# Performance work log

Hardware: AMD Instinct MI355X
Metric: run time of the kernel (lower is better)

## Reference

```python
"""Hybrid bidirectional encoder trunk (Hymba-style parallel head groups).

Each layer: RMSNorm -> one combined input projection whose columns are split
between a multi-head latent attention group (low-rank q / kv compression plus a
decoupled shared rotary key, DeepSeek-V3 style) and a grouped-query attention
group (per-head RMS-normalised q/k, 2-D axial rotary over a GRID_W-wide token
grid, Flux / Qwen-Image style). Both groups attend bidirectionally over all
positions, swept in 128-query blocks. Each group output is RMS-normalised, the
two are concatenated and sent through one output projection, then added to the
residual. A squared-ReLU MLP follows (pre-RMSNorm, residual add). 16 learned
meta tokens are prepended before layer 0 and dropped after the final RMSNorm.

Inputs:  x_prompt (BATCH, SEQ, D_MODEL), x_sample (DEC_BATCH, DEC_SEQ, D_MODEL)
Outputs: (y_prompt (BATCH, SEQ, D_MODEL), y_sample (DEC_BATCH, DEC_SEQ, D_MODEL))
"""
import jax, jax.numpy as jnp
from jax import lax
import numpy as np

D_MODEL = 1024
BATCH = 2
SEQ = 16384
DEPTH = 2
DEC_BATCH = 4
DEC_SEQ = 8192

N_META = 16
GRID_W = 64
Q_BLOCK = 128
ROPE_THETA = 10000.0
NORM_EPS = 1e-6

MLA_HEADS = 8
MLA_Q_LORA = 384
MLA_KV_LORA = 256
MLA_NOPE = 64
MLA_ROPE = 32
MLA_V = 64
MLA_QK = MLA_NOPE + MLA_ROPE
MLA_OUT = MLA_HEADS * MLA_V

GQA_HEADS = 8
GQA_KV_HEADS = 2
GQA_GROUP = GQA_HEADS // GQA_KV_HEADS
GQA_HEAD_DIM = 64
GQA_AXIS_DIM = GQA_HEAD_DIM // 2
GQA_OUT = GQA_HEADS * GQA_HEAD_DIM

MIX_WIDTH = MLA_OUT + GQA_OUT
D_FF = 4 * D_MODEL

IN_SIZES = (MLA_Q_LORA, MLA_KV_LORA, MLA_ROPE,
            GQA_HEADS * GQA_HEAD_DIM, GQA_KV_HEADS * GQA_HEAD_DIM, GQA_KV_HEADS * GQA_HEAD_DIM)
IN_COLS = sum(IN_SIZES)
IN_OFFSETS = tuple(int(v) for v in np.cumsum(IN_SIZES)[:-1])


def rms_norm(x, g):
    xf = x.astype(jnp.float32)
    y = xf * lax.rsqrt(jnp.mean(xf * xf, axis=-1, keepdims=True) + NORM_EPS)
    return (y * g.astype(jnp.float32)).astype(x.dtype)


def inv_freq(dim):
    return 1.0 / (ROPE_THETA ** (jnp.arange(0, dim, 2, dtype=jnp.float32) / dim))


def cos_sin(ang):
    a = jnp.concatenate([ang, ang], axis=-1)
    return jnp.cos(a), jnp.sin(a)


def apply_rope(x, cos, sin):
    half = x.shape[-1] // 2
    x1, x2 = x[..., :half], x[..., half:]
    rot = jnp.concatenate([-x2, x1], axis=-1)
    c = cos[None, :, None, :].astype(x.dtype)
    s = sin[None, :, None, :].astype(x.dtype)
    return x * c + rot * s


def apply_axial_rope(x, row_cs, col_cs):
    xr = apply_rope(x[..., :GQA_AXIS_DIM], *row_cs)
    xc = apply_rope(x[..., GQA_AXIS_DIM:], *col_cs)
    return jnp.concatenate([xr, xc], axis=-1)


def block_attention(q, k, v, scale):
    """Bidirectional softmax attention over all keys, 128-query blocks.
    q: (B, L, Hk, G, D); k: (B, L, Hk, D); v: (B, L, Hk, Dv) -> (B, L, Hk, G, Dv).
    The N_META leading meta queries form their own leading block."""
    B, L, Hk, G, D = q.shape
    n = L - N_META
    nb = n // Q_BLOCK

    def attend(qb):
        s = jnp.einsum('bqhgd,bkhd->bhgqk', qb, k).astype(jnp.float32) * scale
        p = jax.nn.softmax(s, axis=-1).astype(v.dtype)
        return jnp.einsum('bhgqk,bkhe->bqhge', p, v)

    o_meta = attend(q[:, :N_META])
    qr = q[:, N_META:].reshape(B, nb, Q_BLOCK, Hk, G, D)
    qr = jnp.moveaxis(qr, 1, 0)
    o_real = lax.map(attend, qr)
    o_real = jnp.moveaxis(o_real, 0, 1).reshape(B, n, Hk, G, v.shape[-1])
    return jnp.concatenate([o_meta, o_real], axis=1)


def encoder_layer(x, mla_cs, row_cs, col_cs, attn_norm_g, w_in, q_a_norm_g, w_q_b,
                  kv_a_norm_g, w_kv_b, gqa_q_norm_g, gqa_k_norm_g, mla_out_norm_g,
                  gqa_out_norm_g, w_out, mlp_norm_g, w_up, w_down):
    B, L, _ = x.shape
    h = rms_norm(x, attn_norm_g)
    proj = h @ w_in
    c_q, c_kv, k_rope, gq, gk, gv = jnp.split(proj, IN_OFFSETS, axis=-1)

    q = (rms_norm(c_q, q_a_norm_g) @ w_q_b).reshape(B, L, MLA_HEADS, MLA_QK)
    q_pe = apply_rope(q[..., MLA_NOPE:], *mla_cs)
    q_mla = jnp.concatenate([q[..., :MLA_NOPE], q_pe], axis=-1)[:, :, :, None, :]
    kv = (rms_norm(c_kv, kv_a_norm_g) @ w_kv_b).reshape(B, L, MLA_HEADS, MLA_NOPE + MLA_V)
    k_nope, v_mla = kv[..., :MLA_NOPE], kv[..., MLA_NOPE:]
    k_pe = apply_rope(k_rope[:, :, None, :], *mla_cs)
    k_mla = jnp.concatenate(
        [k_nope, jnp.broadcast_to(k_pe, (B, L, MLA_HEADS, MLA_ROPE))], axis=-1)
    o_mla = block_attention(q_mla, k_mla, v_mla, MLA_QK ** -0.5).reshape(B, L, MLA_OUT)

    gq = rms_norm(gq.reshape(B, L, GQA_HEADS, GQA_HEAD_DIM), gqa_q_norm_g)
    gk = rms_norm(gk.reshape(B, L, GQA_KV_HEADS, GQA_HEAD_DIM), gqa_k_norm_g)
    gv = gv.reshape(B, L, GQA_KV_HEADS, GQA_HEAD_DIM)
    gq = apply_axial_rope(gq, row_cs, col_cs).reshape(B, L, GQA_KV_HEADS, GQA_GROUP, GQA_HEAD_DIM)
    gk = apply_axial_rope(gk, row_cs, col_cs)
    o_gqa = block_attention(gq, gk, gv, GQA_HEAD_DIM ** -0.5).reshape(B, L, GQA_OUT)

    mixed = jnp.concatenate([rms_norm(o_mla, mla_out_norm_g),
                             rms_norm(o_gqa, gqa_out_norm_g)], axis=-1) @ w_out
    x = x + mixed

    u = rms_norm(x, mlp_norm_g) @ w_up
    return x + jnp.square(jax.nn.relu(u)) @ w_down


def run_trunk(x, meta_tokens, attn_norm_g, w_in, q_a_norm_g, w_q_b, kv_a_norm_g, w_kv_b,
              gqa_q_norm_g, gqa_k_norm_g, mla_out_norm_g, gqa_out_norm_g, w_out,
              mlp_norm_g, w_up, w_down, final_norm_g):
    B, n, _ = x.shape
    L = n + N_META
    meta = jnp.broadcast_to(meta_tokens.astype(x.dtype)[None], (B, N_META, D_MODEL))
    h = jnp.concatenate([meta, x], axis=1)

    pos = jnp.arange(L, dtype=jnp.float32)
    mla_cs = cos_sin(pos[:, None] * inv_freq(MLA_ROPE)[None, :])

    rows_n = n // GRID_W
    t_rows = jnp.repeat(jnp.arange(rows_n, dtype=jnp.float32), GRID_W)
    t_cols = jnp.tile(jnp.arange(GRID_W, dtype=jnp.float32), rows_n)
    zeros = jnp.zeros((N_META,), jnp.float32)
    f_ax = inv_freq(GQA_AXIS_DIM)
    row_cs = cos_sin(jnp.concatenate([zeros, t_rows])[:, None] * f_ax[None, :])
    col_cs = cos_sin(jnp.concatenate([zeros, t_cols])[:, None] * f_ax[None, :])

    for l in range(DEPTH):
        h = encoder_layer(h, mla_cs, row_cs, col_cs, attn_norm_g[l], w_in[l], q_a_norm_g[l],
                          w_q_b[l], kv_a_norm_g[l], w_kv_b[l], gqa_q_norm_g[l],
                          gqa_k_norm_g[l], mla_out_norm_g[l], gqa_out_norm_g[l], w_out[l],
                          mlp_norm_g[l], w_up[l], w_down[l])
    h = rms_norm(h, final_norm_g)
    return h[:, N_META:]


def setup_inputs(seed: int = 0) -> dict:
    key = jax.random.key(seed)
    ks = jax.random.split(key, 20)
    f32 = jnp.float32

    def w(k, shape, fan_in):
        return jax.random.normal(k, shape, f32) * (fan_in ** -0.5)

    def gain(k, shape):
        return 1.0 + 0.1 * jax.random.normal(k, shape, f32)

    return {
        "x_prompt": jax.random.normal(ks[0], (BATCH, SEQ, D_MODEL), f32),
        "x_sample": jax.random.normal(ks[1], (DEC_BATCH, DEC_SEQ, D_MODEL), f32),
        "meta_tokens": jax.random.normal(ks[2], (N_META, D_MODEL), f32),
        "attn_norm_g": gain(ks[3], (DEPTH, D_MODEL)),
        "w_in": w(ks[4], (DEPTH, D_MODEL, IN_COLS), D_MODEL),
        "q_a_norm_g": gain(ks[5], (DEPTH, MLA_Q_LORA)),
        "w_q_b": w(ks[6], (DEPTH, MLA_Q_LORA, MLA_HEADS * MLA_QK), MLA_Q_LORA),
        "kv_a_norm_g": gain(ks[7], (DEPTH, MLA_KV_LORA)),
        "w_kv_b": w(ks[8], (DEPTH, MLA_KV_LORA, MLA_HEADS * (MLA_NOPE + MLA_V)), MLA_KV_LORA),
        "gqa_q_norm_g": gain(ks[9], (DEPTH, GQA_HEAD_DIM)),
        "gqa_k_norm_g": gain(ks[10], (DEPTH, GQA_HEAD_DIM)),
        "mla_out_norm_g": gain(ks[11], (DEPTH, MLA_OUT)),
        "gqa_out_norm_g": gain(ks[12], (DEPTH, GQA_OUT)),
        "w_out": w(ks[13], (DEPTH, MIX_WIDTH, D_MODEL), MIX_WIDTH),
        "mlp_norm_g": gain(ks[14], (DEPTH, D_MODEL)),
        "w_up": w(ks[15], (DEPTH, D_MODEL, D_FF), D_MODEL),
        "w_down": w(ks[16], (DEPTH, D_FF, D_MODEL), D_FF),
        "final_norm_g": gain(ks[17], (D_MODEL,)),
    }


def reference(x_prompt, x_sample, meta_tokens, attn_norm_g, w_in, q_a_norm_g, w_q_b,
              kv_a_norm_g, w_kv_b, gqa_q_norm_g, gqa_k_norm_g, mla_out_norm_g,
              gqa_out_norm_g, w_out, mlp_norm_g, w_up, w_down, final_norm_g):
    y_prompt = run_trunk(x_prompt, meta_tokens, attn_norm_g, w_in, q_a_norm_g, w_q_b,
                         kv_a_norm_g, w_kv_b, gqa_q_norm_g, gqa_k_norm_g, mla_out_norm_g,
                         gqa_out_norm_g, w_out, mlp_norm_g, w_up, w_down, final_norm_g)
    y_sample = run_trunk(x_sample, meta_tokens, attn_norm_g, w_in, q_a_norm_g, w_q_b,
                         kv_a_norm_g, w_kv_b, gqa_q_norm_g, gqa_k_norm_g, mla_out_norm_g,
                         gqa_out_norm_g, w_out, mlp_norm_g, w_up, w_down, final_norm_g)
    return (y_prompt, y_sample)
```

## Files before the change

kernel.hip:

```cpp
#include <hip/hip_runtime.h>
#include <hip/hip_cooperative_groups.h>
#include <stdint.h>
#include <cstdio>
namespace cg = cooperative_groups;

#ifndef PROBE_MASK
#define PROBE_MASK 0
#endif
#ifndef MK_MULTI
#define MK_MULTI 0
#endif

typedef unsigned short u16;
typedef short bf16x8 __attribute__((ext_vector_type(8)));
typedef float f32x16 __attribute__((ext_vector_type(16)));
typedef unsigned u32x4 __attribute__((ext_vector_type(4)));
typedef unsigned u32x2 __attribute__((ext_vector_type(2)));
typedef float f32x2v __attribute__((ext_vector_type(2)));
typedef __bf16 bf16x2v __attribute__((ext_vector_type(2)));
#define DI __device__ __forceinline__
#define WAVE_LDS_FENCE() asm volatile("s_waitcnt lgkmcnt(0)" ::: "memory")
#define MFMA(a, b, c) __builtin_amdgcn_mfma_f32_32x32x16_bf16((a), (b), (c), 0, 0, 0)

constexpr int MPAD = 66304;
constexpr int NTM = 518;
constexpr float EPS = 1e-6f;
constexpr float LOG2E = 1.4426950408889634f;
constexpr float QSCALE_M = 0.10206207261596575f * LOG2E;
constexpr float QSCALE_G = 0.125f * LOG2E;

constexpr size_t SZ_WIN = 1536ull * 1024, SZ_WQB = 768ull * 384, SZ_WKVB = 1024ull * 256, SZ_WOUT = 1024ull * 1024,
                 SZ_WUP = 4096ull * 1024, SZ_WDN = 1024ull * 4096;
constexpr size_t WO_IN = 0, WO_QB = WO_IN + SZ_WIN, WO_KVB = WO_QB + SZ_WQB, WO_OUT = WO_KVB + SZ_WKVB, WO_UP = WO_OUT + SZ_WOUT,
                 WO_DN = WO_UP + SZ_WUP, W_LAYER = WO_DN + SZ_WDN;
constexpr size_t OFF_W = 0;
constexpr size_t OFF_TAB = OFF_W + 2 * W_LAYER * 2;
constexpr size_t OFF_XMETA = OFF_TAB + 16400ull * 16 * 8;
constexpr size_t OFF_SSQ = OFF_XMETA + 96ull * 1024 * 4;
constexpr size_t OFF_CNT = OFF_SSQ + 4ull * MPAD * 4;
constexpr size_t OFF_HN = OFF_CNT + 1024;
constexpr size_t OFF_CQ = OFF_HN + (size_t)MPAD * 1024 * 2;
constexpr size_t OFF_CKV = OFF_CQ + (size_t)MPAD * 384 * 2;
constexpr size_t OFF_KN = OFF_CKV + (size_t)MPAD * 256 * 2;
constexpr size_t OFF_KPE = OFF_KN + (size_t)MPAD * 512 * 2;
constexpr size_t OFF_VMT = OFF_KPE + (size_t)MPAD * 32 * 2;
constexpr size_t OFF_QG = OFF_VMT + (size_t)MPAD * 512 * 2;
constexpr size_t OFF_KG = OFF_QG + (size_t)MPAD * 512 * 2;
constexpr size_t OFF_VGT = OFF_KG + (size_t)MPAD * 128 * 2;
constexpr size_t OFF_END = OFF_VGT + (size_t)MPAD * 128 * 2;
constexpr size_t OFF_U = OFF_CQ;
static_assert(OFF_U + (size_t)259 * 128 * 4096 * 2 <= OFF_END, "U fits");
static_assert(OFF_END <= 536870912ull, "workspace");

struct Params {
  const float* xp; const float* xs; const float* meta;
  const float* attn_g; const float* w_in; const float* qa_g; const float* w_qb; const float* kva_g; const float* w_kvb;
  const float* gq_g; const float* gk_g; const float* mo_g; const float* go_g; const float* w_out; const float* mlp_g;
  const float* w_up; const float* w_dn; const float* fin_g;
  float* out; char* ws;
  int phase_lo, phase_hi, probe, pad_;
};

DI unsigned pack2(float a, float b) { f32x2v f = {a, b}; bf16x2v v = __builtin_convertvector(f, bf16x2v); return __builtin_bit_cast(unsigned, v); }
DI u16 f2bf(float a) { return (u16)(pack2(a, 0.f) & 0xffffu); }
DI void store4(u16* dst, float a, float b, float c, float d) { u32x2 v = {pack2(a, b), pack2(c, d)}; *(u32x2*)dst = v; }
DI int crow(int i, int h) { return (i & 3) + 8 * (i >> 2) + 4 * h; }
DI int swap23(int r) { return (r & 0x13) | ((r & 4) << 1) | ((r & 8) >> 1); }
DI float xhalf(float v) { return __shfl_xor(v, 32); }

DI void decode_tile(int T, int& seq, int& i) {
  if (T < 258) { seq = (T >= 129) ? 1 : 0; i = T - seq * 129; }
  else { int u = T - 258; int q = u / 65; seq = 2 + q; i = u - q * 65; }
}
DI int seq_base(int seq) { return seq < 2 ? seq * 16512 : 33024 + (seq - 2) * 8320; }

DI const float* xrow_src(const Params& p, int g, bool from_input) {
  int T = g >> 7, r = g & 127, seq, i; decode_tile(T, seq, i);
  if (i == 0) {
    if (r < 112) return nullptr;
    return from_input ? p.meta + (size_t)(r - 112) * 1024 : (const float*)(p.ws + OFF_XMETA) + (size_t)(seq * 16 + r - 112) * 1024;
  }
  int j = (i - 1) * 128 + r;
  if (seq < 2) { size_t row = (size_t)seq * 16384 + j; return from_input ? p.xp + row * 1024 : p.out + row * 1024; }
  size_t row = (size_t)(seq - 2) * 8192 + j;
  return from_input ? p.xs + row * 1024 : p.out + (32768 + row) * 1024;
}
DI float* xrow_dst(const Params& p, int g) {
  int T = g >> 7, r = g & 127, seq, i; decode_tile(T, seq, i);
  if (i == 0) {
    if (r < 112) return nullptr;
    return (float*)(p.ws + OFF_XMETA) + (size_t)(seq * 16 + r - 112) * 1024;
  }
  int j = (i - 1) * 128 + r;
  if (seq < 2) { size_t row = (size_t)seq * 16384 + j; return p.out + row * 1024; }
  size_t row = (size_t)(seq - 2) * 8192 + j;
  return p.out + (32768 + row) * 1024;
}

DI int mapcol(int kind, int n) {
  if (kind == 1) { if (n < 640) return n; if (n < 1408) return n + 32; if (n < 1440) return 640 + (n - 1408); return -1; }
  if (kind == 2) { if (n < 512) return (n >> 6) * 96 + (n & 63); int m = n - 512; return (m >> 5) * 96 + 64 + (m & 31); }
  if (kind == 3) { if (n < 512) return (n >> 6) * 128 + (n & 63); int m = n - 512; return (m >> 6) * 128 + 64 + (m & 63); }
  return n;
}
DI void prep_weight(const float* __restrict__ src, int Nsrc, u16* __restrict__ dst, int Nout, int K, const float* gA, const float* gB,
                    int ksplit, int kind, int gtid, int gthreads) {
  const int total = Nout * (K >> 3);
  for (int u = gtid; u < total; u += gthreads) {
    const int n = u % Nout, kc = u / Nout;
    const int col = mapcol(kind, n);
    const int k = kc * 8;
    float v[8];
#pragma unroll
    for (int j = 0; j < 8; ++j) {
      float x = 0.f;
      if (col >= 0) {
        x = src[(size_t)(k + j) * Nsrc + col];
        if (gA) x *= (k + j < ksplit) ? gA[k + j] : gB[k + j - ksplit];
      }
      v[j] = x;
    }
    u32x4 o = {pack2(v[0], v[1]), pack2(v[2], v[3]), pack2(v[4], v[5]), pack2(v[6], v[7])};
    *(u32x4*)(dst + (size_t)n * K + k) = o;
  }
}

DI void phase_prep(const Params& p, int tid) {
  const int gtid = blockIdx.x * 256 + tid, gthreads = gridDim.x * 256;
  u16* W = (u16*)(p.ws + OFF_W);
  for (int l = 0; l < 2; ++l) {
    u16* Wl = W + (size_t)l * W_LAYER;
    prep_weight(p.w_in + (size_t)l * 1024 * 1440, 1440, Wl + WO_IN, 1536, 1024, nullptr, nullptr, 0, 1, gtid, gthreads);
    prep_weight(p.w_qb + (size_t)l * 384 * 768, 768, Wl + WO_QB, 768, 384, p.qa_g + l * 384, p.qa_g + l * 384, 384, 2, gtid, gthreads);
    prep_weight(p.w_kvb + (size_t)l * 256 * 1024, 1024, Wl + WO_KVB, 1024, 256, p.kva_g + l * 256, p.kva_g + l * 256, 256, 3, gtid, gthreads);
    prep_weight(p.w_out + (size_t)l * 1024 * 1024, 1024, Wl + WO_OUT, 1024, 1024, p.mo_g + l * 512, p.go_g + l * 512, 512, 0, gtid, gthreads);
    prep_weight(p.w_up + (size_t)l * 1024 * 4096, 4096, Wl + WO_UP, 4096, 1024, nullptr, nullptr, 0, 0, gtid, gthreads);
    prep_weight(p.w_dn + (size_t)l * 4096 * 1024, 1024, Wl + WO_DN, 1024, 4096, nullptr, nullptr, 0, 0, gtid, gthreads);
  }
  float2* tab = (float2*)(p.ws + OFF_TAB);
  for (int u = gtid; u < 16400 * 16; u += gthreads) {
    const int pos = u >> 4, f = u & 15;
    const float invf = 1.0f / powf(10000.0f, (float)(2 * f) / 32.0f);
    const float ang = (float)pos * invf;
    const double rev = (double)ang * 0.15915494309189535;
    const double fr = rev - rint(rev);
    const float x = (float)(2.0 * fr);
    tab[u] = make_float2(cospif(x), sinpif(x));
  }
  float* xm = (float*)(p.ws + OFF_XMETA);
  for (int u = gtid; u < 96 * 1024; u += gthreads) xm[u] = p.meta[u & 16383];
  int* cnt = (int*)(p.ws + OFF_CNT);
  if (gtid < 64) cnt[gtid] = 0;
}

DI void phase_norm(const Params& p, const float* __restrict__ gain, bool from_input, bool zero_ssq, int tid) {
  const int lane = tid & 63;
  const int gw = blockIdx.x * 4 + (tid >> 6), nw = gridDim.x * 4;
  u16* HN = (u16*)(p.ws + OFF_HN);
  float* ssq = (float*)(p.ws + OFF_SSQ);
  for (int g = gw; g < MPAD; g += nw) {
    const float* xr = xrow_src(p, g, from_input);
    u16* hr = HN + (size_t)g * 1024;
    if (!xr) {
      u32x4 z = {0u, 0u, 0u, 0u};
      *(u32x4*)(hr + lane * 16) = z;
      *(u32x4*)(hr + lane * 16 + 8) = z;
    } else {
      float4 v[4];
#pragma unroll
      for (int q = 0; q < 4; ++q) v[q] = ((const float4*)xr)[lane + 64 * q];
      float ss = 0.f;
#pragma unroll
      for (int q = 0; q < 4; ++q) ss += v[q].x * v[q].x + v[q].y * v[q].y + v[q].z * v[q].z + v[q].w * v[q].w;
#pragma unroll
      for (int o = 32; o >= 1; o >>= 1) ss += __shfl_xor(ss, o);
      const float rstd = rsqrtf(ss * (1.0f / 1024.0f) + EPS);
#pragma unroll
      for (int q = 0; q < 4; ++q) {
        const float4 gg = ((const float4*)gain)[lane + 64 * q];
        store4(hr + 4 * (lane + 64 * q), v[q].x * rstd * gg.x, v[q].y * rstd * gg.y, v[q].z * rstd * gg.z, v[q].w * rstd * gg.w);
      }
    }
    if (zero_ssq && lane < 4) ssq[(size_t)lane * MPAD + g] = 0.f;
  }
}

DI void phase_final(const Params& p, int tid) {
  const int lane = tid & 63;
  const int gw = blockIdx.x * 4 + (tid >> 6), nw = gridDim.x * 4;
  for (int g = gw; g < MPAD; g += nw) {
    if (((g >> 7) == 0) || ((g >> 7) == 129) || ((g >> 7) >= 258 && ((g >> 7) - 258) % 65 == 0)) continue;
    float* xr = xrow_dst(p, g);
    float4 v[4];
#pragma unroll
    for (int q = 0; q < 4; ++q) v[q] = ((const float4*)xr)[lane + 64 * q];
    float ss = 0.f;
#pragma unroll
    for (int q = 0; q < 4; ++q) ss += v[q].x * v[q].x + v[q].y * v[q].y + v[q].z * v[q].z + v[q].w * v[q].w;
#pragma unroll
    for (int o = 32; o >= 1; o >>= 1) ss += __shfl_xor(ss, o);
    const float rstd = rsqrtf(ss * (1.0f / 1024.0f) + EPS);
#pragma unroll
    for (int q = 0; q < 4; ++q) {
      const float4 gg = ((const float4*)p.fin_g)[lane + 64 * q];
      float4 o = make_float4(v[q].x * rstd * gg.x, v[q].y * rstd * gg.y, v[q].z * rstd * gg.z, v[q].w * rstd * gg.w);
      ((float4*)xr)[lane + 64 * q] = o;
    }
  }
}

constexpr int GP = 72;
struct APLin { const u16* A; int lda; DI const u16* ptr(int row, int k0) const { return A + (size_t)row * lda + k0; } };
struct APMix { const u16* QM; const u16* QG;
  DI const u16* ptr(int row, int k0) const { return k0 < 512 ? QM + (size_t)row * 768 + (k0 >> 6) * 96 : QG + (size_t)row * 512 + (k0 - 512); } };

template <bool MIDK, class AP, class EPI>
DI void gemm_tile(const AP& ap, const u16* __restrict__ W, int ldw, int K, int m0, int n0, const EPI& epi, char* smem, float r0, float r1, int tid, bool dry) {
  constexpr int SBUF = 2 * 128 * GP;
  u16* sA = (u16*)smem;
  u16* sB = sA + 128 * GP;
  const int lane = tid & 63, wave = tid >> 6, r = lane & 31, h = lane >> 5, wm = wave >> 1, wn = wave & 1;
  const int lrow = tid >> 3, lkc = (tid & 7) * 8;
  u32x4 ra0[4], rb0[4], ra1[4], rb1[4];
  f32x16 acc[2][2];
#pragma unroll
  for (int a = 0; a < 2; ++a)
#pragma unroll
    for (int b = 0; b < 2; ++b)
#pragma unroll
      for (int i = 0; i < 16; ++i) acc[a][b][i] = 0.f;
  const int nk = K >> 6;
#define GLOADQ(RA, RB, KT, q) do { const int k0_ = (KT) << 6; \
    RA[q] = *(const u32x4*)(ap.ptr(m0 + lrow + 32 * (q), k0_) + lkc); RB[q] = *(const u32x4*)(W + (size_t)(n0 + lrow + 32 * (q)) * ldw + k0_ + lkc); } while (0)
#define GLOAD(RA, RB, KT) do { GLOADQ(RA, RB, KT, 0); GLOADQ(RA, RB, KT, 1); GLOADQ(RA, RB, KT, 2); GLOADQ(RA, RB, KT, 3); } while (0)
#define SSTOREQ(RA, RB, ST, q) do { \
    *(u32x4*)(sA + (ST) * SBUF + (lrow + 32 * (q)) * GP + lkc) = RA[q]; *(u32x4*)(sB + (ST) * SBUF + (lrow + 32 * (q)) * GP + lkc) = RB[q]; } while (0)
#define SSTORE(RA, RB, ST) do { SSTOREQ(RA, RB, ST, 0); SSTOREQ(RA, RB, ST, 1); SSTOREQ(RA, RB, ST, 2); SSTOREQ(RA, RB, ST, 3); } while (0)
#define FLOAD(F, ST, ks) do { _Pragma("unroll") for (int a = 0; a < 2; ++a) { \
    F[a] = *(const bf16x8*)(sB + (ST) * SBUF + (wn * 64 + a * 32 + r) * GP + (ks) * 16 + h * 8); \
    F[2 + a] = *(const bf16x8*)(sA + (ST) * SBUF + (wm * 64 + a * 32 + r) * GP + (ks) * 16 + h * 8); } } while (0)
#define FMMA(F) do { _Pragma("unroll") for (int a = 0; a < 2; ++a) _Pragma("unroll") for (int b = 0; b < 2; ++b) acc[a][b] = MFMA(F[a], F[2 + b], acc[a][b]); } while (0)
  bf16x8 f0[4], f1[4];
  GLOAD(ra0, rb0, 0);
  GLOAD(ra1, rb1, 1);
  __syncthreads();
  SSTORE(ra0, rb0, 0);
  if (nk > 2) GLOAD(ra0, rb0, 2);
  __syncthreads();
  for (int kt = 0; kt < nk; kt += 2) {
    const bool l3 = kt + 3 < nk, s2 = kt + 2 < nk, l4 = kt + 4 < nk;
    FLOAD(f0, 0, 0); FLOAD(f1, 0, 1);
    FMMA(f0); SSTOREQ(ra1, rb1, 1, 0); if (l3) GLOADQ(ra1, rb1, kt + 3, 0);
    FLOAD(f0, 0, 2);
    FMMA(f1); SSTOREQ(ra1, rb1, 1, 1); if (l3) GLOADQ(ra1, rb1, kt + 3, 1);
    FLOAD(f1, 0, 3);
    FMMA(f0); SSTOREQ(ra1, rb1, 1, 2); if (l3) GLOADQ(ra1, rb1, kt + 3, 2);
    FMMA(f1); SSTOREQ(ra1, rb1, 1, 3); if (l3) GLOADQ(ra1, rb1, kt + 3, 3);
    __syncthreads();
    FLOAD(f0, 1, 0); FLOAD(f1, 1, 1);
    FMMA(f0); if (s2) SSTOREQ(ra0, rb0, 0, 0); if (l4) GLOADQ(ra0, rb0, kt + 4, 0);
    FLOAD(f0, 1, 2);
    FMMA(f1); if (s2) SSTOREQ(ra0, rb0, 0, 1); if (l4) GLOADQ(ra0, rb0, kt + 4, 1);
    FLOAD(f1, 1, 3);
    FMMA(f0); if (s2) SSTOREQ(ra0, rb0, 0, 2); if (l4) GLOADQ(ra0, rb0, kt + 4, 2);
    FMMA(f1); if (s2) SSTOREQ(ra0, rb0, 0, 3); if (l4) GLOADQ(ra0, rb0, kt + 4, 3);
    if (MIDK && kt == 6) {
#pragma unroll
      for (int a = 0; a < 2; ++a)
#pragma unroll
        for (int i = 0; i < 16; ++i) { acc[a][0][i] *= r0; acc[a][1][i] *= r1; }
    }
    __syncthreads();
  }
#undef GLOADQ
#undef SSTOREQ
#undef FLOAD
#undef FMMA
#undef GLOAD
#undef SSTORE
  if (!dry) epi(acc, n0 + wn * 64, m0 + wm * 64, lane, (u16*)smem + wave * 64 * GP);
}

struct ColId { DI int operator()(int ch) const { return ch * 8; } };
struct ColRope { DI int operator()(int ch) const { return (ch >> 2) * 96 + (ch & 3) * 8; } };

template <class COLF>
DI void stage_store(f32x16 (&acc)[2][2], u16* wl, int lane, u16* dst0, size_t pitch, const COLF& colf) {
  const int r = lane & 31, h = lane >> 5;
#pragma unroll
  for (int rb = 0; rb < 2; ++rb)
#pragma unroll
    for (int lb = 0; lb < 2; ++lb)
#pragma unroll
      for (int g4 = 0; g4 < 4; ++g4)
        store4(wl + (lb * 32 + r) * GP + rb * 32 + 8 * g4 + 4 * h, acc[rb][lb][4 * g4], acc[rb][lb][4 * g4 + 1], acc[rb][lb][4 * g4 + 2], acc[rb][lb][4 * g4 + 3]);
  WAVE_LDS_FENCE();
#pragma unroll
  for (int it = 0; it < 8; ++it) {
    const int row = it * 8 + (lane >> 3), ch = lane & 7;
    const u32x4 v = *(const u32x4*)(wl + row * GP + ch * 8);
    *(u32x4*)(dst0 + (size_t)row * pitch + colf(ch)) = v;
  }
  WAVE_LDS_FENCE();
}

DI void rope16(float (&v)[16], const float2* __restrict__ tabrow, int h) {
#pragma unroll
  for (int i = 0; i < 8; ++i) {
    const int f = (i & 3) + 8 * (i >> 2) + 4 * h;
    const float2 cs = tabrow[f];
    const float x1 = v[i], x2 = v[i + 8];
    v[i] = x1 * cs.x - x2 * cs.y;
    v[i + 8] = x2 * cs.x + x1 * cs.y;
  }
}

struct EpiIn {
  u16 *CQ, *CKV, *QG, *KG, *VGT, *KPE; float *ssq_q, *ssq_kv; const float *gq_g, *gk_g; const float2* tab;
  DI void operator()(f32x16 (&acc)[2][2], int nb, int mb, int lane, u16* wl) const {
    const int r = lane & 31, h = lane >> 5;
    int seq, it; decode_tile(mb >> 7, seq, it);
#pragma unroll
    for (int ti = 0; ti < 2; ++ti) {
      const int g = mb + ti * 32 + r, rr = g & 127;
      if (nb < 640) {
        float ss = 0.f;
#pragma unroll
        for (int fi = 0; fi < 2; ++fi)
#pragma unroll
          for (int i = 0; i < 16; ++i) ss += acc[fi][ti][i] * acc[fi][ti][i];
        ss += xhalf(ss);
        if (h == 0) unsafeAtomicAdd((nb < 384 ? ssq_q : ssq_kv) + g, ss);
      } else if (nb < 1280) {
        const bool isq = nb < 1152;
        const float* gg = isq ? gq_g : gk_g;
        float ss = 0.f;
#pragma unroll
        for (int fi = 0; fi < 2; ++fi)
#pragma unroll
          for (int i = 0; i < 16; ++i) ss += acc[fi][ti][i] * acc[fi][ti][i];
        ss += xhalf(ss);
        const float rstd = rsqrtf(ss * (1.0f / 64.0f) + EPS);
        const float osc = isq ? QSCALE_G : 1.0f;
        int prow = 0, pcol = 0;
        if (it > 0) { const int j = (it - 1) * 128 + rr; prow = j >> 6; pcol = j & 63; }
        u16* dst = isq ? QG + (size_t)g * 512 + (nb - 640) : KG + (size_t)g * 128 + (nb - 1152);
#pragma unroll
        for (int fi = 0; fi < 2; ++fi) {
          const int pos = fi == 0 ? prow : pcol;
          float v[16];
#pragma unroll
          for (int i = 0; i < 16; ++i) v[i] = acc[fi][ti][i] * rstd * gg[fi * 32 + crow(i, h)];
          rope16(v, tab + pos * 16, h);
#pragma unroll
          for (int g4 = 0; g4 < 4; ++g4)
            store4(dst + fi * 32 + 8 * g4 + 4 * h, v[4 * g4] * osc, v[4 * g4 + 1] * osc, v[4 * g4 + 2] * osc, v[4 * g4 + 3] * osc);
        }
      } else if (nb < 1408) {
#pragma unroll
        for (int fi = 0; fi < 2; ++fi)
#pragma unroll
          for (int i = 0; i < 16; ++i) VGT[(size_t)(nb - 1280 + fi * 32 + crow(i, h)) * MPAD + g] = f2bf(acc[fi][ti][i]);
      } else if (nb == 1408) {
        int pos = 128 * it + rr - 112; pos = pos < 0 ? 0 : pos;
        float v[16];
#pragma unroll
        for (int i = 0; i < 16; ++i) v[i] = acc[0][ti][i];
        rope16(v, tab + pos * 16, h);
#pragma unroll
        for (int g4 = 0; g4 < 4; ++g4) store4(KPE + (size_t)g * 32 + 8 * g4 + 4 * h, v[4 * g4], v[4 * g4 + 1], v[4 * g4 + 2], v[4 * g4 + 3]);
      }
    }
    if (nb < 384) stage_store(acc, wl, lane, CQ + (size_t)mb * 384 + nb, 384, ColId());
    else if (nb < 640) stage_store(acc, wl, lane, CKV + (size_t)mb * 256 + (nb - 384), 256, ColId());
  }
};

struct EpiQB {
  u16* QM; const float* ssq_q; const float2* tab;
  DI void operator()(f32x16 (&acc)[2][2], int nb, int mb, int lane, u16* wl) const {
    const int r = lane & 31, h = lane >> 5;
    int seq, it; decode_tile(mb >> 7, seq, it);
#pragma unroll
    for (int ti = 0; ti < 2; ++ti) {
      const int g = mb + ti * 32 + r, rr = g & 127;
      const float sc = rsqrtf(ssq_q[g] * (1.0f / 384.0f) + EPS) * QSCALE_M;
      if (nb < 512) {
#pragma unroll
        for (int fi = 0; fi < 2; ++fi)
#pragma unroll
          for (int i = 0; i < 16; ++i) acc[fi][ti][i] *= sc;
      } else {
        int pos = 128 * it + rr - 112; pos = pos < 0 ? 0 : pos;
#pragma unroll
        for (int fi = 0; fi < 2; ++fi) {
          float v[16];
#pragma unroll
          for (int i = 0; i < 16; ++i) v[i] = acc[fi][ti][i] * sc;
          rope16(v, tab + pos * 16, h);
#pragma unroll
          for (int i = 0; i < 16; ++i) acc[fi][ti][i] = v[i];
        }
      }
    }
    if (nb < 512) stage_store(acc, wl, lane, QM + (size_t)mb * 768 + (nb >> 6) * 96, 768, ColId());
    else stage_store(acc, wl, lane, QM + (size_t)mb * 768 + ((nb - 512) >> 5) * 96 + 64, 768, ColRope());
  }
};

struct EpiKVB {
  u16 *KN, *VMT; const float* ssq_kv;
  DI void operator()(f32x16 (&acc)[2][2], int nb, int mb, int lane, u16* wl) const {
    const int r = lane & 31, h = lane >> 5;
#pragma unroll
    for (int ti = 0; ti < 2; ++ti) {
      const int g = mb + ti * 32 + r;
      const float sc = rsqrtf(ssq_kv[g] * (1.0f / 256.0f) + EPS);
      if (nb < 512) {
#pragma unroll
        for (int fi = 0; fi < 2; ++fi)
#pragma unroll
          for (int i = 0; i < 16; ++i) acc[fi][ti][i] *= sc;
      } else {
#pragma unroll
        for (int fi = 0; fi < 2; ++fi)
#pragma unroll
          for (int i = 0; i < 16; ++i) VMT[(size_t)(nb - 512 + fi * 32 + crow(i, h)) * MPAD + g] = f2bf(acc[fi][ti][i] * sc);
      }
    }
    if (nb < 512) stage_store(acc, wl, lane, KN + (size_t)mb * 512 + nb, 512, ColId());
  }
};

DI void res_bases(const Params& p, int mt, bool from_input, const float*& sb, float*& db, int& minrow) {
  int seq, it; decode_tile(mt, seq, it);
  float* xm = (float*)(p.ws + OFF_XMETA);
  if (it == 0) {
    minrow = 112;
    db = xm + ((ptrdiff_t)seq * 16 - 112) * 1024;
    sb = from_input ? p.meta - 112 * 1024 : db;
  } else {
    minrow = 0;
    const size_t row = seq < 2 ? (size_t)seq * 16384 + (size_t)(it - 1) * 128 : 32768 + (size_t)(seq - 2) * 8192 + (size_t)(it - 1) * 128;
    db = p.out + row * 1024;
    sb = from_input ? (seq < 2 ? p.xp + row * 1024 : p.xs + (row - 32768) * 1024) : db;
  }
}

struct EpiRes {
  const float* sb; float* db; int minrow; float fin0, fin1;
  DI void operator()(f32x16 (&acc)[2][2], int nb, int mb, int lane, u16* wl) const {
    const int r = lane & 31, h = lane >> 5, mbl = mb & 127;
    float* wf = (float*)wl;
#pragma unroll
    for (int fi = 0; fi < 2; ++fi) {
#pragma unroll
      for (int ti = 0; ti < 2; ++ti) {
        const float sc = ti == 0 ? fin0 : fin1;
#pragma unroll
        for (int g4 = 0; g4 < 4; ++g4) {
          float4 o = make_float4(acc[fi][ti][4 * g4] * sc, acc[fi][ti][4 * g4 + 1] * sc, acc[fi][ti][4 * g4 + 2] * sc, acc[fi][ti][4 * g4 + 3] * sc);
          *(float4*)(wf + (ti * 32 + r) * 36 + 8 * g4 + 4 * h) = o;
        }
      }
      WAVE_LDS_FENCE();
#pragma unroll
      for (int it = 0; it < 8; ++it) {
        const int row = it * 8 + (lane >> 3), ch = lane & 7;
        const float4 a = *(const float4*)(wf + row * 36 + ch * 4);
        const int trow = mbl + row;
        if (trow >= minrow) {
          const size_t off = (size_t)trow * 1024 + nb + fi * 32 + ch * 4;
          float4 x = *(const float4*)(sb + off);
          x.x += a.x; x.y += a.y; x.z += a.z; x.w += a.w;
          *(float4*)(db + off) = x;
        }
      }
      WAVE_LDS_FENCE();
    }
  }
};

struct EpiUp {
  u16* U0;
  DI void operator()(f32x16 (&acc)[2][2], int nb, int mb, int lane, u16* wl) const {
#pragma unroll
    for (int ti = 0; ti < 2; ++ti)
#pragma unroll
      for (int fi = 0; fi < 2; ++fi)
#pragma unroll
        for (int i = 0; i < 16; ++i) { const float a = fmaxf(acc[fi][ti][i], 0.f); acc[fi][ti][i] = a * a; }
    stage_store(acc, wl, lane, U0 + (size_t)mb * 4096 + nb, 4096, ColId());
  }
};

constexpr float ATT_THR = 8.0f;

template <int DQK>
struct AttnCtx {
  static constexpr int KP = DQK + 8, NKS = DQK / 16, KCH = DQK / 8, NKL = 64 * KCH / 256, KBUF = 64 * KP, VBUF = 64 * GP;
  const u16 *Kb, *KPEb, *Vt; int kpitch, rowk0, nt, tid, r, h, sr;
  u16 *sK, *sV;
  bf16x8 qf[NKS], kone, qm;
  f32x16 o[2];
  float mref, l;
  u32x4 rk[NKL], rv[2];

  int koff[NKL], voff[2];
  DI void init_offs() {
#pragma unroll
    for (int q = 0; q < NKL; ++q) {
      const int c = tid + 256 * q, row = c / KCH, cc = c % KCH;
      koff[q] = (DQK == 96 && cc >= 8) ? row * 32 + (cc - 8) * 8 : row * kpitch + cc * 8;
    }
#pragma unroll
    for (int q = 0; q < 2; ++q) { const int c = tid + 256 * q, dv = c >> 3, kc = c & 7; voff[q] = dv * MPAD + kc * 8; }
  }
  DI void gload_k(int t) {
    const int row0 = rowk0 + t * 64;
    const u16* kt = Kb + (size_t)row0 * kpitch;
    const u16* pt = KPEb + (size_t)row0 * 32;
#pragma unroll
    for (int q = 0; q < NKL; ++q) {
      const int c = tid + 256 * q, cc = c % KCH;
      rk[q] = *(const u32x4*)(((DQK == 96 && cc >= 8) ? pt : kt) + koff[q]);
    }
  }
  DI void gload_v(int t) {
    const u16* vt = Vt + (rowk0 + t * 64);
#pragma unroll
    for (int q = 0; q < 2; ++q) rv[q] = *(const u32x4*)(vt + voff[q]);
  }
  DI void sstore_k(int buf) {
#pragma unroll
    for (int q = 0; q < NKL; ++q) {
      const int c = tid + 256 * q, row = c / KCH, cc = c % KCH;
      *(u32x4*)(sK + buf * KBUF + row * KP + cc * 8) = rk[q];
    }
  }
  DI void sstore_v(int buf) {
#pragma unroll
    for (int q = 0; q < 2; ++q) {
      const int c = tid + 256 * q, dv = c >> 3, kc = c & 7;
      *(u32x4*)(sV + buf * VBUF + dv * GP + kc * 8) = rv[q];
    }
  }
  DI void qk(int buf, f32x16 (&s)[2]) {
    const u16* kb = sK + buf * KBUF + sr * KP + h * 8;
#pragma unroll
    for (int kb2 = 0; kb2 < 2; ++kb2)
#pragma unroll
      for (int i = 0; i < 16; ++i) s[kb2][i] = 0.f;
#pragma unroll
    for (int ks = 0; ks < NKS; ++ks)
#pragma unroll
      for (int kb2 = 0; kb2 < 2; ++kb2) {
        const bf16x8 a = *(const bf16x8*)(kb + kb2 * 32 * KP + ks * 16);
        s[kb2] = MFMA(a, qf[ks], s[kb2]);
      }
    s[0] = MFMA(kone, qm, s[0]);
    s[1] = MFMA(kone, qm, s[1]);
  }
  template <int PAR>
  DI void step(int t, f32x16 (&cur)[2], f32x16 (&nxt)[2]) {
    if (t + 1 < nt) sstore_k(PAR ^ 1);
    if (t > 0) sstore_v(PAR);
    __syncthreads();
    if (t + 1 < nt) qk(PAR ^ 1, nxt);
    float mx = fmaxf(cur[0][0], cur[1][0]);
#pragma unroll
    for (int i = 1; i < 16; ++i) mx = fmaxf(fmaxf(cur[0][i], cur[1][i]), mx);
    if (__builtin_amdgcn_ballot_w64(mx > ATT_THR) != 0ull) {
      asm volatile("" ::: "memory");
      mx = fmaxf(mx, xhalf(mx));
      const float want = mref + fmaxf(mx, 0.f);
      const float mn = __uint_as_float(pack2(want, 0.f) << 16);
      const float d = mn - mref;
      const float alpha = __builtin_amdgcn_exp2f(-d);
      mref = mn;
      l *= alpha;
#pragma unroll
      for (int a = 0; a < 2; ++a)
#pragma unroll
        for (int i = 0; i < 16; ++i) { o[a][i] *= alpha; cur[a][i] -= d; nxt[a][i] -= d; }
      u32x4 q4 = {h == 0 ? (pack2(-mn, 0.f) & 0xffffu) : 0u, 0u, 0u, 0u};
      qm = __builtin_bit_cast(bf16x8, q4);
    }
    float psum = 0.f;
#pragma unroll
    for (int kb2 = 0; kb2 < 2; ++kb2)
#pragma unroll
      for (int i = 0; i < 16; ++i) { const float pv = __builtin_amdgcn_exp2f(cur[kb2][i]); cur[kb2][i] = pv; psum += pv; }
    l += psum;
    if (t + 2 < nt) gload_k(t + 2);
    if (t + 1 < nt) gload_v(t + 1);
    const u16* vb = sV + PAR * VBUF + r * GP + h * 8;
#pragma unroll
    for (int kb2 = 0; kb2 < 2; ++kb2)
#pragma unroll
      for (int s2 = 0; s2 < 2; ++s2) {
        u32x4 pk = {pack2(cur[kb2][8 * s2], cur[kb2][8 * s2 + 1]), pack2(cur[kb2][8 * s2 + 2], cur[kb2][8 * s2 + 3]),
                    pack2(cur[kb2][8 * s2 + 4], cur[kb2][8 * s2 + 5]), pack2(cur[kb2][8 * s2 + 6], cur[kb2][8 * s2 + 7])};
        const bf16x8 pf = __builtin_bit_cast(bf16x8, pk);
#pragma unroll
        for (int db = 0; db < 2; ++db) {
          const bf16x8 a = *(const bf16x8*)(vb + db * 32 * GP + kb2 * 32 + s2 * 16);
          o[db] = MFMA(a, pf, o[db]);
        }
      }
  }
};

template <int DQK>
DI void attn_item(const u16* __restrict__ Qb, int qpitch, const u16* __restrict__ Kb, int kpitch, const u16* __restrict__ KPEb,
                  const u16* __restrict__ Vt, float* __restrict__ ssq, int rowq0, int rowk0, int nt, char* smem, int tid, bool dry) {
  typedef AttnCtx<DQK> C;
  C c;
  const int lane = tid & 63, wave = tid >> 6, r = lane & 31, h = lane >> 5;
  c.Kb = Kb; c.KPEb = KPEb; c.Vt = Vt; c.kpitch = kpitch; c.rowk0 = rowk0; c.nt = nt; c.tid = tid; c.r = r; c.h = h; c.sr = swap23(r);
  c.sK = (u16*)smem; c.sV = c.sK + 2 * C::KBUF;
  c.init_offs();
  const int myrow = rowq0 + wave * 32 + r;
  {
    const u16* qrow = Qb + (size_t)myrow * qpitch + h * 8;
#pragma unroll
    for (int ks = 0; ks < C::NKS; ++ks) c.qf[ks] = *(const bf16x8*)(qrow + ks * 16);
  }
#pragma unroll
  for (int a = 0; a < 2; ++a)
#pragma unroll
    for (int i = 0; i < 16; ++i) c.o[a][i] = 0.f;
  c.mref = 0.f; c.l = 0.f;
  {
    u32x4 k1 = {h == 0 ? 0x3F80u : 0u, 0u, 0u, 0u}, z4 = {0u, 0u, 0u, 0u};
    c.kone = __builtin_bit_cast(bf16x8, k1); c.qm = __builtin_bit_cast(bf16x8, z4);
  }
  f32x16 sa[2], sb[2];
  c.gload_k(0); c.gload_v(0);
  __syncthreads();
  c.sstore_k(0); c.sstore_v(0);
  if (nt > 1) c.gload_k(1);
  __syncthreads();
  c.qk(0, sa);
#pragma unroll
  for (int i = 0; i < 16; ++i) {
    sa[0][i] = -1e30f;
    if (swap23(crow(i, h)) < 16) sa[1][i] = -1e30f;
  }
  int t = 0;
  for (; t + 1 < nt; t += 2) {
    c.template step<0>(t, sa, sb);
    c.template step<1>(t + 1, sb, sa);
  }
  if (t < nt) c.template step<0>(t, sa, sb);
  if (dry) return;
  float l = c.l;
  l += xhalf(l);
  const float inv = 1.0f / l;
  float ss = 0.f;
  u16* orow = (u16*)Qb + (size_t)myrow * qpitch;
#pragma unroll
  for (int db = 0; db < 2; ++db)
#pragma unroll
    for (int g4 = 0; g4 < 4; ++g4) {
      const float a0 = c.o[db][4 * g4] * inv, a1 = c.o[db][4 * g4 + 1] * inv, a2 = c.o[db][4 * g4 + 2] * inv, a3 = c.o[db][4 * g4 + 3] * inv;
      ss += a0 * a0 + a1 * a1 + a2 * a2 + a3 * a3;
      store4(orow + db * 32 + 8 * g4 + 4 * h, a0, a1, a2, a3);
    }
  ss += xhalf(ss);
  if (h == 0) unsafeAtomicAdd(ssq + myrow, ss);
}

constexpr int N_ITEMS = 8288;
DI void phase_attn(const Params& p, int layer, char* smem, int* s_item, int tid, bool dry) {
  int* cnt = (int*)(p.ws + OFF_CNT) + layer + (dry ? 2 : 0);
  u16* QM = (u16*)(p.ws + OFF_HN);
  const u16* KN = (const u16*)(p.ws + OFF_KN);
  const u16* KPE = (const u16*)(p.ws + OFF_KPE);
  const u16* VMT = (const u16*)(p.ws + OFF_VMT);
  u16* QG = (u16*)(p.ws + OFF_QG);
  const u16* KG = (const u16*)(p.ws + OFF_KG);
  const u16* VGT = (const u16*)(p.ws + OFF_VGT);
  float* ssq = (float*)(p.ws + OFF_SSQ);
  for (;;) {
    if (tid == 0) *s_item = atomicAdd(cnt, 1);
    __syncthreads();
    const int it = *s_item;
    __syncthreads();
    if (it >= N_ITEMS) break;
    int grp, seq, head, qi, nt;
    if (it < 4128) { grp = it / 2064; const int u = it - grp * 2064; const int sh = u / 129; qi = u - sh * 129; seq = sh >> 3; head = sh & 7; nt = 257; }
    else { const int u0 = it - 4128; grp = u0 / 2080; const int u = u0 - grp * 2080; const int sh = u / 65; qi = u - sh * 65; seq = 2 + (sh >> 3); head = sh & 7; nt = 129; }
    const int P = seq_base(seq);
    if (grp == 0)
      attn_item<96>(QM + head * 96, 768, KN + head * 64, 512, KPE, VMT + (size_t)head * 64 * MPAD, ssq + 2 * (size_t)MPAD, P + qi * 128, P + 64, nt, smem, tid, dry);
    else
      attn_item<64>(QG + head * 64, 512, KG + (head >> 2) * 64, 128, nullptr, VGT + (size_t)(head >> 2) * 64 * MPAD, ssq + 3 * (size_t)MPAD, P + qi * 128, P + 64, nt, smem, tid, dry);
  }
}

__global__ void __launch_bounds__(256, 2) mega(Params pin) {
  __shared__ __attribute__((aligned(16))) char smem[2 * 2 * 128 * GP * 2];
  __shared__ int s_item;
  const int G = gridDim.x, b = blockIdx.x;
  const int vb = ((G & 7) == 0) ? ((b & 7) * (G >> 3) + (b >> 3)) : b;
  for (int st = pin.phase_lo; st < pin.phase_hi; ++st) {
    int ph; bool dry = false;
    if (st == 0) ph = 0;
    else if (st == 41) ph = 21;
    else {
      const int u = st - 1, lay = u / 20, v = u - lay * 20, sb = v >> 1;
      dry = (v & 1) == 0;
      if (dry && !((pin.probe >> sb) & 1)) continue;
      ph = 1 + lay * 10 + sb;
    }
    if (st > pin.phase_lo) cg::this_grid().sync();
    Params p = pin;
    asm volatile("" : "+s"(p.xp), "+s"(p.xs), "+s"(p.meta), "+s"(p.attn_g), "+s"(p.w_in), "+s"(p.qa_g), "+s"(p.w_qb), "+s"(p.kva_g), "+s"(p.w_kvb), "+s"(p.gq_g));
    asm volatile("" : "+s"(p.gk_g), "+s"(p.mo_g), "+s"(p.go_g), "+s"(p.w_out), "+s"(p.mlp_g), "+s"(p.w_up), "+s"(p.w_dn), "+s"(p.fin_g), "+s"(p.out), "+s"(p.ws));
    int tid = threadIdx.x;
    asm volatile("" : "+v"(tid));
    const int lane = tid & 63, wave = tid >> 6, r = lane & 31;
    float* ssq = (float*)(p.ws + OFF_SSQ);
    const float2* tab = (const float2*)(p.ws + OFF_TAB);
    if (ph == 0) { phase_prep(p, tid); continue; }
    if (ph == 21) { phase_final(p, tid); continue; }
    const int layer = (ph - 1) / 10, sub = (ph - 1) % 10;
    const u16* Wl = (const u16*)(p.ws + OFF_W) + (size_t)layer * W_LAYER;
    if (sub == 0) {
      phase_norm(p, p.attn_g + layer * 1024, layer == 0, true, tid);
    } else if (sub == 1) {
      EpiIn e; e.CQ = (u16*)(p.ws + OFF_CQ); e.CKV = (u16*)(p.ws + OFF_CKV); e.QG = (u16*)(p.ws + OFF_QG); e.KG = (u16*)(p.ws + OFF_KG);
      e.VGT = (u16*)(p.ws + OFF_VGT); e.KPE = (u16*)(p.ws + OFF_KPE); e.ssq_q = ssq; e.ssq_kv = ssq + MPAD;
      e.gq_g = p.gq_g + layer * 64; e.gk_g = p.gk_g + layer * 64; e.tab = tab;
      APLin ap{(const u16*)(p.ws + OFF_HN), 1024};
      for (int t = vb; t < NTM * 12; t += G) { const int mt = t / 12, nt = t - mt * 12; gemm_tile<false>(ap, Wl + WO_IN, 1024, 1024, mt * 128, nt * 128, e, smem, 1.f, 1.f, tid, dry); }
    } else if (sub == 2) {
      EpiQB e2; e2.QM = (u16*)(p.ws + OFF_HN); e2.ssq_q = ssq; e2.tab = tab;
      EpiKVB e3; e3.KN = (u16*)(p.ws + OFF_KN); e3.VMT = (u16*)(p.ws + OFF_VMT); e3.ssq_kv = ssq + MPAD;
      APLin a2{(const u16*)(p.ws + OFF_CQ), 384};
      APLin a3{(const u16*)(p.ws + OFF_CKV), 256};
      for (int t = vb; t < NTM * 14; t += G) {
        if (t < NTM * 6) { const int mt = t / 6, nt = t - mt * 6; gemm_tile<false>(a2, Wl + WO_QB, 384, 384, mt * 128, nt * 128, e2, smem, 1.f, 1.f, tid, dry); }
        else { const int u = t - NTM * 6; const int mt = u >> 3, nt = u & 7; gemm_tile<false>(a3, Wl + WO_KVB, 256, 256, mt * 128, nt * 128, e3, smem, 1.f, 1.f, tid, dry); }
      }
    } else if (sub == 3) {
      phase_attn(p, layer, smem, &s_item, tid, dry);
    } else if (sub == 4) {
      APMix ap{(const u16*)(p.ws + OFF_HN), (const u16*)(p.ws + OFF_QG)};
      for (int t = vb; t < NTM * 8; t += G) {
        const int mt = t >> 3, nt = t & 7;
        const int g0 = mt * 128 + (wave >> 1) * 64 + r;
        const float ra0 = rsqrtf(ssq[2 * (size_t)MPAD + g0] * (1.0f / 512.0f) + EPS), rg0 = rsqrtf(ssq[3 * (size_t)MPAD + g0] * (1.0f / 512.0f) + EPS);
        const float ra1 = rsqrtf(ssq[2 * (size_t)MPAD + g0 + 32] * (1.0f / 512.0f) + EPS), rg1 = rsqrtf(ssq[3 * (size_t)MPAD + g0 + 32] * (1.0f / 512.0f) + EPS);
        EpiRes e; res_bases(p, mt, layer == 0, e.sb, e.db, e.minrow); e.fin0 = rg0; e.fin1 = rg1;
        gemm_tile<true>(ap, Wl + WO_OUT, 1024, 1024, mt * 128, nt * 128, e, smem, ra0 / rg0, ra1 / rg1, tid, dry);
      }
    } else if (sub == 5) {
      phase_norm(p, p.mlp_g + layer * 1024, false, false, tid);
    } else if (sub == 6 || sub == 8) {
      const int mh = (sub - 6) >> 1;
      EpiUp e; e.U0 = (u16*)(p.ws + OFF_U) - (size_t)mh * 259 * 128 * 4096;
      APLin ap{(const u16*)(p.ws + OFF_HN), 1024};
      for (int t = vb; t < 259 * 32; t += G) {
        int ml, nt;
        if (t < 256 * 32) { const int blk = t >> 6, w = t & 63; ml = (blk >> 2) * 8 + (w >> 3); nt = (blk & 3) * 8 + (w & 7); }
        else { ml = t >> 5; nt = t & 31; }
        gemm_tile<false>(ap, Wl + WO_UP, 1024, 1024, (mh * 259 + ml) * 128, nt * 128, e, smem, 1.f, 1.f, tid, dry);
      }
    } else {
      const int mh = (sub - 7) >> 1;
      APLin ap{(const u16*)(p.ws + OFF_U) - (size_t)mh * 259 * 128 * 4096, 4096};
      for (int t = vb; t < 259 * 8; t += G) {
        const int mt = mh * 259 + (t >> 3), nt = t & 7;
        EpiRes e; res_bases(p, mt, false, e.sb, e.db, e.minrow); e.fin0 = 1.f; e.fin1 = 1.f;
        gemm_tile<false>(ap, Wl + WO_DN, 4096, 4096, mt * 128, nt * 128, e, smem, 1.f, 1.f, tid, dry);
      }
    }
  }
}

extern "C" void kernel_launch(void* const* d_in, const int* in_sizes, int n_in, void* d_out, int out_size, void* d_ws, size_t ws_size,
                              hipStream_t stream) {
  static int grid_blocks = 0;
  if (!grid_blocks) {
    int dev = 0, cus = 0, per_cu = 0;
    hipGetDevice(&dev);
    hipDeviceGetAttribute(&cus, hipDeviceAttributeMultiprocessorCount, dev);
    hipOccupancyMaxActiveBlocksPerMultiprocessor(&per_cu, mega, 256, 0);
    if (per_cu > 2) per_cu = 2;
    if (per_cu < 1) per_cu = 1;
    grid_blocks = cus * per_cu;
  }
  Params p{};
  p.xp = (const float*)d_in[0]; p.xs = (const float*)d_in[1]; p.meta = (const float*)d_in[2];
  p.attn_g = (const float*)d_in[3]; p.w_in = (const float*)d_in[4]; p.qa_g = (const float*)d_in[5]; p.w_qb = (const float*)d_in[6];
  p.kva_g = (const float*)d_in[7]; p.w_kvb = (const float*)d_in[8]; p.gq_g = (const float*)d_in[9]; p.gk_g = (const float*)d_in[10];
  p.mo_g = (const float*)d_in[11]; p.go_g = (const float*)d_in[12]; p.w_out = (const float*)d_in[13]; p.mlp_g = (const float*)d_in[14];
  p.w_up = (const float*)d_in[15]; p.w_dn = (const float*)d_in[16]; p.fin_g = (const float*)d_in[17];
  p.out = (float*)d_out; p.ws = (char*)d_ws;
#if MK_MULTI
  for (int ph = 0; ph < 42; ++ph) {
    p.phase_lo = ph; p.phase_hi = ph + 1; p.probe = PROBE_MASK;
    if (ph > 0 && ph < 41 && ((ph - 1) & 1) == 0 && !((PROBE_MASK >> (((ph - 1) % 20) >> 1)) & 1)) continue;
    hipLaunchKernelGGL(mega, dim3(grid_blocks), dim3(256), 0, stream, p);
  }
#else
  p.phase_lo = 0; p.phase_hi = 42; p.probe = PROBE_MASK;
  void* args[] = {&p};
  hipError_t e = hipLaunchCooperativeKernel((void*)mega, dim3(grid_blocks), dim3(256), args, 0, stream);
  if (e != hipSuccess) fprintf(stderr, "cooperative launch failed: %s (grid %d)\n", hipGetErrorString(e), grid_blocks);
#endif
}
```

Baseline: 15.61 ms.

## Replace cooperative grid sync with hierarchical per-XCD atomic barrier

Swaps cg::this_grid().sync() between megakernel phases for a two-level barrier. Blocks first arrive on a counter for their own XCD, read from the hardware XCC id register, and the last block of each XCD then arrives on a top-level counter. This cuts cross-die atomic traffic at each of roughly forty phase boundaries. The barrier adds spin timeouts and memory fences, and it risks incorrect ordering or hangs if the block counting per XCD is wrong.

After: 15.06 ms. -3.5%, faster.

```diff
diff --git a/kernel.hip b/kernel.hip
--- a/kernel.hip
+++ b/kernel.hip
@@ -38,7 +38,8 @@
 constexpr size_t OFF_XMETA = OFF_TAB + 16400ull * 16 * 8;
 constexpr size_t OFF_SSQ = OFF_XMETA + 96ull * 1024 * 4;
 constexpr size_t OFF_CNT = OFF_SSQ + 4ull * MPAD * 4;
-constexpr size_t OFF_HN = OFF_CNT + 1024;
+constexpr size_t OFF_BAR = OFF_CNT + 1024;
+constexpr size_t OFF_HN = OFF_BAR + 16384;
 constexpr size_t OFF_CQ = OFF_HN + (size_t)MPAD * 1024 * 2;
 constexpr size_t OFF_CKV = OFF_CQ + (size_t)MPAD * 384 * 2;
 constexpr size_t OFF_KN = OFF_CKV + (size_t)MPAD * 256 * 2;
@@ -151,6 +152,8 @@
   for (int u = gtid; u < 96 * 1024; u += gthreads) xm[u] = p.meta[u & 16383];
   int* cnt = (int*)(p.ws + OFF_CNT);
   if (gtid < 64) cnt[gtid] = 0;
+  unsigned* bar = (unsigned*)(p.ws + OFF_BAR);
+  if (gtid < 4096) bar[gtid] = 0u;
 }
 
 DI void phase_norm(const Params& p, const float* __restrict__ gain, bool from_input, bool zero_ssq, int tid) {
@@ -699,9 +702,84 @@
   }
 }
 
+#define XB_TMO      128
+#define XB_XCNT(j)  (256  + 64 * (j))
+#define XB_XSUB(j)  (1280 + 64 * (j))
+#define XB_XGEN(j)  (2304 + 64 * (j))
+#define XB_TOP      3328
+#define XB_TOPGEN   3392
+#define XCD_BAR_WORDS 3456
+#define XB_SPIN_CAP (1u << 18)
+#define LAS __attribute__((address_space(3)))
+
+__device__ __forceinline__ unsigned xb_ld(unsigned* p)              { return __hip_atomic_load(p, __ATOMIC_RELAXED, __HIP_MEMORY_SCOPE_AGENT); }
+__device__ __forceinline__ unsigned xb_add(unsigned* p, unsigned v) { return __hip_atomic_fetch_add(p, v, __ATOMIC_RELAXED, __HIP_MEMORY_SCOPE_AGENT); }
+__device__ __forceinline__ unsigned xb_xcc_id() { return (unsigned)__builtin_amdgcn_s_getreg((3 << 11) | 20) & 0xFu; }
+#define XB_SPIN(cond, bar) do { unsigned _sp = 0; while (cond) { __builtin_amdgcn_s_sleep(1); \
+    if ((++_sp & 255u) == 0u) { if (xb_ld(&(bar)[XB_TMO])) break; if (_sp > XB_SPIN_CAP) { atomicAdd(&(bar)[XB_TMO], 1u); break; } } } } while (0)
+
+struct XcdBarrier {
+    unsigned* bar; unsigned x;
+    volatile LAS unsigned* st;
+};
+
+__device__ __forceinline__ XcdBarrier xcd_barrier_post(unsigned* bar, volatile LAS unsigned* st) {
+    XcdBarrier b; b.bar = bar; b.x = xb_xcc_id(); b.st = st;
+    if (threadIdx.x == 0) (void)xb_add(&bar[XB_XCNT(b.x)], 1u);
+    return b;
+}
+__device__ __forceinline__ void xcd_barrier_complete(unsigned* bar, unsigned x, unsigned& nloc, unsigned& nx) {
+    const unsigned G = gridDim.x * gridDim.y * gridDim.z;
+    unsigned sum, cnt, mine, sp = 0u;
+    for (;;) {
+        sum = 0u; cnt = 0u; mine = 0u;
+#pragma unroll
+        for (unsigned j = 0; j < 16; ++j) { const unsigned c = xb_ld(&bar[XB_XCNT(j)]); sum += c; cnt += (c > 0u) ? 1u : 0u; mine = (j == x) ? c : mine; }
+        if (sum == G) break;
+        __builtin_amdgcn_s_sleep(1);
+        if ((++sp & 255u) == 0u) { if (xb_ld(&bar[XB_TMO])) break; if (sp > XB_SPIN_CAP) { atomicAdd(&bar[XB_TMO], 1u); break; } }
+    }
+    nloc = mine > 0u ? mine : 1u; nx = cnt > 0u ? cnt : 1u;
+}
+
+__device__ __forceinline__ void xcd_barrier(const XcdBarrier& b) {
+    asm volatile("s_waitcnt vmcnt(0)" ::: "memory");
+    __syncthreads();
+    if (threadIdx.x == 0) {
+        unsigned* bar = b.bar;
+        __builtin_amdgcn_s_waitcnt(0);
+        unsigned nloc = b.st[0], nx = b.st[1];
+        if (nloc == 0u) { xcd_barrier_complete(bar, b.x, nloc, nx); b.st[0] = nloc; b.st[1] = nx; }
+        const unsigned old = xb_add(&bar[XB_XSUB(b.x)], 1u);
+        const unsigned gen = old / nloc;
+        if (old + 1u == (gen + 1u) * nloc) {
+            __builtin_amdgcn_fence(__ATOMIC_RELEASE, "agent");
+            asm volatile("s_waitcnt vmcnt(0)" ::: "memory");
+            const unsigned og = xb_add(&bar[XB_TOP], 1u);
+            const unsigned tg = og / nx;
+            if (og + 1u == (tg + 1u) * nx) xb_add(&bar[XB_TOPGEN], 1u);
+            else XB_SPIN(xb_ld(&bar[XB_TOPGEN]) == tg, bar);
+            __builtin_amdgcn_fence(__ATOMIC_ACQUIRE, "agent");
+            xb_add(&bar[XB_XGEN(b.x)], 1u);
+            asm volatile("s_waitcnt vmcnt(0)" ::: "memory");
+        } else {
+            XB_SPIN(xb_ld(&bar[XB_XGEN(b.x)]) == gen, bar);
+            __builtin_amdgcn_fence(__ATOMIC_ACQUIRE, "agent");
+            asm volatile("s_waitcnt vmcnt(0)" ::: "memory");
+        }
+    }
+    __syncthreads();
+}
+
+
 __global__ void __launch_bounds__(256, 2) mega(Params pin) {
   __shared__ __attribute__((aligned(16))) char smem[2 * 2 * 128 * GP * 2];
   __shared__ int s_item;
+  __shared__ uint4 xb_words;
+  if (threadIdx.x == 0) xb_words = make_uint4(0u, 0u, 0u, 0u);
+  __syncthreads();
+  XcdBarrier xb; xb.bar = nullptr; xb.x = 0u; xb.st = (volatile LAS unsigned*)&xb_words;
+  bool xb_posted = false;
   const int G = gridDim.x, b = blockIdx.x;
   const int vb = ((G & 7) == 0) ? ((b & 7) * (G >> 3) + (b >> 3)) : b;
   for (int st = pin.phase_lo; st < pin.phase_hi; ++st) {
@@ -714,7 +792,13 @@
       if (dry && !((pin.probe >> sb) & 1)) continue;
       ph = 1 + lay * 10 + sb;
     }
-    if (st > pin.phase_lo) cg::this_grid().sync();
+    if (st > pin.phase_lo) {
+      if (!xb_posted) {
+        cg::this_grid().sync();
+        xb = xcd_barrier_post((unsigned*)(pin.ws + OFF_BAR), (volatile LAS unsigned*)&xb_words);
+        xb_posted = true;
+      } else xcd_barrier(xb);
+    }
     Params p = pin;
     asm volatile("" : "+s"(p.xp), "+s"(p.xs), "+s"(p.meta), "+s"(p.attn_g), "+s"(p.w_in), "+s"(p.qa_g), "+s"(p.w_qb), "+s"(p.kva_g), "+s"(p.w_kvb), "+s"(p.gq_g));
     asm volatile("" : "+s"(p.gk_g), "+s"(p.mo_g), "+s"(p.go_g), "+s"(p.w_out), "+s"(p.mlp_g), "+s"(p.w_up), "+s"(p.w_dn), "+s"(p.fin_g), "+s"(p.out), "+s"(p.ws));
```
